# Optimization experiments

Measured on AMD Instinct MI355X. Metric: run time of the kernel, lower is better.

Reference implementation:

```python
import math
import jax
import jax.numpy as jnp
from jax import lax

D_MODEL = 2048
BATCH = 8
SEQ = 4096
DEPTH = 2

GRID_W = 64
CTX_LEN = 256
HEAD_DIM = 128
GROUP_WIDTH = 512
N_GROUPS = 4
MIX_WIDTH = N_GROUPS * GROUP_WIDTH
GQA_HEADS = 4
GQA_KV_HEADS = 2
DIFF_HEADS = 4
DIFF_QK_DIM = 64
DIFF_V_DIM = 128
WIN_HEADS = 4
WIN_KV_HEADS = 2
WINDOW = 128
MLA_HEADS = 4
MLA_Q_RANK = 512
MLA_KV_RANK = 256
MLA_NOPE = 128
MLA_ROPE = 64
MLA_V = 128
MLA_QK_DIM = MLA_NOPE + MLA_ROPE
D_FF = ((8 * D_MODEL + 3 * 256 - 1) // (3 * 256)) * 256
Q_BLOCK = 128
N_NBR = (WINDOW + Q_BLOCK - 1) // Q_BLOCK
BAND = (2 * N_NBR + 1) * Q_BLOCK
ROPE_BASE = 10000.0
NORM_EPS = 1e-6
NEG_INF = -1e30
IN_SPLITS = (
    GQA_HEADS * HEAD_DIM, GQA_KV_HEADS * HEAD_DIM, GQA_KV_HEADS * HEAD_DIM,
    DIFF_HEADS * 2 * DIFF_QK_DIM, DIFF_HEADS * 2 * DIFF_QK_DIM, DIFF_HEADS * DIFF_V_DIM,
    WIN_HEADS * HEAD_DIM, WIN_KV_HEADS * HEAD_DIM, WIN_KV_HEADS * HEAD_DIM,
    MLA_Q_RANK, MLA_KV_RANK, MLA_ROPE,
)
IN_COLS = sum(IN_SPLITS)


def rmsnorm(x, g):
    xf = x.astype(jnp.float32)
    y = xf * lax.rsqrt(jnp.mean(xf * xf, axis=-1, keepdims=True) + NORM_EPS)
    return (y * g.astype(jnp.float32)).astype(x.dtype)


def modulate(h, shift, scale):
    return h * (1.0 + scale) + shift


def softmax_f32(s):
    return jax.nn.softmax(s.astype(jnp.float32), axis=-1)


def axial_rope_tables(n_tokens, dim):
    rows = n_tokens // GRID_W
    row = jnp.broadcast_to(jnp.arange(rows)[:, None], (rows, GRID_W)).reshape(-1).astype(jnp.float32)
    col = jnp.broadcast_to(jnp.arange(GRID_W)[None, :], (rows, GRID_W)).reshape(-1).astype(jnp.float32)
    quarter = dim // 4
    inv_freq = ROPE_BASE ** (-jnp.arange(quarter, dtype=jnp.float32) / quarter)
    ang = jnp.concatenate([row[:, None] * inv_freq, col[:, None] * inv_freq], axis=-1)
    return jnp.cos(ang), jnp.sin(ang)


def apply_rope(x, rope):
    cos, sin = rope
    shape = (cos.shape[0],) + (1,) * (x.ndim - 3) + (cos.shape[1],)
    cos, sin = cos.reshape(shape), sin.reshape(shape)
    xf = x.astype(jnp.float32)
    half = x.shape[-1] // 2
    x1, x2 = xf[..., :half], xf[..., half:]
    return jnp.concatenate([x1 * cos - x2 * sin, x2 * cos + x1 * sin], axis=-1).astype(x.dtype)


def split_columns(y):
    offsets = []
    acc = 0
    for w in IN_SPLITS[:-1]:
        acc += w
        offsets.append(acc)
    return jnp.split(y, offsets, axis=-1)


def to_blocks(a):
    b, t = a.shape[:2]
    return jnp.moveaxis(a.reshape(b, t // Q_BLOCK, Q_BLOCK, *a.shape[2:]), 1, 0)


def from_blocks(a):
    nb, b = a.shape[:2]
    return jnp.moveaxis(a, 0, 1).reshape(b, nb * Q_BLOCK, *a.shape[3:])


def sweep_query_blocks(block_fn, *qs):
    return from_blocks(lax.map(block_fn, tuple(to_blocks(q) for q in qs)))


def dense_gqa(q, k, v, scale):
    def block(args):
        (qb,) = args
        s = jnp.einsum('bqgrd,bkgd->bgrqk', qb, k) * scale
        p = softmax_f32(s).astype(v.dtype)
        return jnp.einsum('bgrqk,bkge->bqgre', p, v)
    o = sweep_query_blocks(block, q)
    return o.reshape(o.shape[0], o.shape[1], -1)


def diff_attention(q1, q2, k1, k2, v, lam, scale):
    def block(args):
        q1b, q2b = args
        p1 = softmax_f32(jnp.einsum('bqhd,bkhd->bhqk', q1b, k1) * scale)
        p2 = softmax_f32(jnp.einsum('bqhd,bkhd->bhqk', q2b, k2) * scale)
        return jnp.einsum('bhqk,bkhe->bqhe', (p1 - lam * p2).astype(v.dtype), v)
    return sweep_query_blocks(block, q1, q2)


def sink_attention_block(qb, k, v, sink, scale, mask):
    s = jnp.einsum('bqgrd,bkgd->bgrqk', qb, k).astype(jnp.float32) * scale
    if mask is not None:
        s = jnp.where(mask, s, NEG_INF)
    sink_col = jnp.broadcast_to(sink.astype(jnp.float32)[None, :, :, None, None], s.shape[:-1] + (1,))
    p = softmax_f32(jnp.concatenate([s, sink_col], axis=-1))[..., :-1]
    return jnp.einsum('bgrqk,bkge->bqgre', p.astype(v.dtype), v)


def windowed_sink_attention(q, k, v, k_ctx, v_ctx, sink, scale):
    b, t = q.shape[:2]
    nb = t // Q_BLOCK
    pad = N_NBR * Q_BLOCK

    def band(a):
        ap = jnp.pad(a, ((0, 0), (pad, pad), (0, 0), (0, 0)))
        ab = ap.reshape(b, nb + 2 * N_NBR, Q_BLOCK, *a.shape[2:])
        banded = jnp.concatenate([ab[:, j:j + nb] for j in range(2 * N_NBR + 1)], axis=2)
        return jnp.moveaxis(banded, 1, 0)

    blk = jnp.arange(nb)[:, None, None]
    q_pos = blk * Q_BLOCK + jnp.arange(Q_BLOCK)[None, :, None]
    k_pos = (blk - N_NBR) * Q_BLOCK + jnp.arange(BAND)[None, None, :]
    band_mask = (jnp.abs(q_pos - k_pos) <= WINDOW) & (k_pos >= 0) & (k_pos < t)
    ctx_mask = jnp.ones((Q_BLOCK, k_ctx.shape[1]), dtype=bool)

    def block(args):
        qb, kb, vb, mb = args
        keys = jnp.concatenate([k_ctx, kb], axis=1)
        vals = jnp.concatenate([v_ctx, vb], axis=1)
        return sink_attention_block(qb, keys, vals, sink, scale, jnp.concatenate([ctx_mask, mb], axis=-1))

    o = from_blocks(lax.map(block, (to_blocks(q), band(k), band(v), band_mask)))
    return o.reshape(b, t, -1)


def mixer_gqa(q, k, v, qc, kc, vc, q_gain, k_gain, rope, need_ctx_out):
    rep = GQA_HEADS // GQA_KV_HEADS
    scale = HEAD_DIM ** -0.5

    def prep(q, k, v, rotate):
        b, t = q.shape[:2]
        q = rmsnorm(q.reshape(b, t, GQA_HEADS, HEAD_DIM), q_gain)
        k = rmsnorm(k.reshape(b, t, GQA_KV_HEADS, HEAD_DIM), k_gain)
        if rotate:
            q, k = apply_rope(q, rope), apply_rope(k, rope)
        return q.reshape(b, t, GQA_KV_HEADS, rep, HEAD_DIM), k, v.reshape(b, t, GQA_KV_HEADS, HEAD_DIM)

    q, k, v = prep(q, k, v, True)
    qc, kc, vc = prep(qc, kc, vc, False)
    out = dense_gqa(q, jnp.concatenate([kc, k], axis=1), jnp.concatenate([vc, v], axis=1), scale)
    out_c = dense_gqa(qc, kc, vc, scale) if need_ctx_out else None
    return out, out_c


def mixer_diff(q, k, v, qc, kc, vc, lq1, lk1, lq2, lk2, subln, lam_init, rope, need_ctx_out):
    scale = DIFF_QK_DIM ** -0.5
    f32 = jnp.float32
    lam = (jnp.exp(jnp.sum(lq1.astype(f32) * lk1.astype(f32)))
           - jnp.exp(jnp.sum(lq2.astype(f32) * lk2.astype(f32))) + lam_init)

    def prep(q, k, v, rotate):
        b, t = q.shape[:2]
        q = q.reshape(b, t, DIFF_HEADS, 2, DIFF_QK_DIM)
        k = k.reshape(b, t, DIFF_HEADS, 2, DIFF_QK_DIM)
        q1, q2, k1, k2 = q[:, :, :, 0], q[:, :, :, 1], k[:, :, :, 0], k[:, :, :, 1]
        if rotate:
            q1, q2, k1, k2 = (apply_rope(a, rope) for a in (q1, q2, k1, k2))
        return q1, q2, k1, k2, v.reshape(b, t, DIFF_HEADS, DIFF_V_DIM)

    def finish(o):
        o = rmsnorm(o, subln) * (1.0 - lam_init)
        return o.reshape(o.shape[0], o.shape[1], -1)

    q1, q2, k1, k2, v = prep(q, k, v, True)
    q1c, q2c, k1c, k2c, vc = prep(qc, kc, vc, False)
    out = diff_attention(q1, q2, jnp.concatenate([k1c, k1], axis=1), jnp.concatenate([k2c, k2], axis=1),
                         jnp.concatenate([vc, v], axis=1), lam, scale)
    out_c = finish(diff_attention(q1c, q2c, k1c, k2c, vc, lam, scale)) if need_ctx_out else None
    return finish(out), out_c


def mixer_window(q, k, v, qc, kc, vc, sinks, rope, need_ctx_out):
    rep = WIN_HEADS // WIN_KV_HEADS
    scale = HEAD_DIM ** -0.5
    sink = sinks.reshape(WIN_KV_HEADS, rep)

    def prep(q, k, v, rotate):
        b, t = q.shape[:2]
        q = q.reshape(b, t, WIN_HEADS, HEAD_DIM)
        k = k.reshape(b, t, WIN_KV_HEADS, HEAD_DIM)
        if rotate:
            q, k = apply_rope(q, rope), apply_rope(k, rope)
        return q.reshape(b, t, WIN_KV_HEADS, rep, HEAD_DIM), k, v.reshape(b, t, WIN_KV_HEADS, HEAD_DIM)

    q, k, v = prep(q, k, v, True)
    qc, kc, vc = prep(qc, kc, vc, False)
    out = windowed_sink_attention(q, k, v, kc, vc, sink, scale)
    out_c = None
    if need_ctx_out:
        oc = sink_attention_block(qc, kc, vc, sink, scale, None)
        out_c = oc.reshape(oc.shape[0], oc.shape[1], -1)
    return out, out_c


def mixer_mla(cq, ckv, kr, cqc, ckvc, krc, q_norm, w_uq, kv_norm, w_ukv, rope, need_ctx_out):
    scale = MLA_QK_DIM ** -0.5

    def prep(cq, ckv, kr, rotate):
        b, t = cq.shape[:2]
        q = (rmsnorm(cq, q_norm) @ w_uq).reshape(b, t, MLA_HEADS, MLA_QK_DIM)
        kv = (rmsnorm(ckv, kv_norm) @ w_ukv).reshape(b, t, MLA_HEADS, MLA_NOPE + MLA_V)
        q_nope, q_rot = q[..., :MLA_NOPE], q[..., MLA_NOPE:]
        k_nope, v = kv[..., :MLA_NOPE], kv[..., MLA_NOPE:]
        if rotate:
            q_rot, kr = apply_rope(q_rot, rope), apply_rope(kr, rope)
        k_rot = jnp.broadcast_to(kr[:, :, None, :], (b, t, MLA_HEADS, MLA_ROPE))
        q = jnp.concatenate([q_nope, q_rot], axis=-1).reshape(b, t, MLA_HEADS, 1, MLA_QK_DIM)
        return q, jnp.concatenate([k_nope, k_rot], axis=-1), v

    q, k, v = prep(cq, ckv, kr, True)
    qc, kc, vc = prep(cqc, ckvc, krc, False)
    out = dense_gqa(q, jnp.concatenate([kc, k], axis=1), jnp.concatenate([vc, v], axis=1), scale)
    out_c = dense_gqa(qc, kc, vc, scale) if need_ctx_out else None
    return out, out_c


def swiglu(h, w_gate, w_up, w_down):
    return (jax.nn.silu(h @ w_gate) * (h @ w_up)) @ w_down


def trunk_layer(x, ctx, mod_lat, mod_ctx, lp, ropes, lam_init, need_ctx_out):
    rope_hd, rope_diff, rope_mla = ropes
    m = jnp.split(mod_lat, 6, axis=-1)
    mc = jnp.split(mod_ctx, 6, axis=-1)
    h = modulate(rmsnorm(x, lp['norm_pre_mix']), m[0], m[1])
    hc = modulate(rmsnorm(ctx, lp['norm_pre_mix']), mc[0], mc[1])
    p = split_columns(h @ lp['w_in'])
    pc = split_columns(hc @ lp['w_in'])
# ... rest of the reference not shown
```

## Files before the change

### kernel.hip

```cpp
#include <hip/hip_runtime.h>
#include <hip/hip_cooperative_groups.h>
#include <cstdio>
#include <cmath>
namespace cg = cooperative_groups;

typedef unsigned short bf16_t;
typedef short bf16x8 __attribute__((ext_vector_type(8)));
typedef short s16x4 __attribute__((ext_vector_type(4)));
typedef float f32x2 __attribute__((ext_vector_type(2)));
typedef float f32x4 __attribute__((ext_vector_type(4)));
typedef float f32x16 __attribute__((ext_vector_type(16)));
typedef unsigned u32x2 __attribute__((ext_vector_type(2)));
typedef unsigned u32x4 __attribute__((ext_vector_type(4)));
#define LAS __attribute__((address_space(3)))

constexpr int NLAT = 32768, NCTX = 2048, NROWS = NLAT + NCTX, DM = 2048, SEQ = 4096, CTXL = 256, NB = 8;
constexpr int INC = 4416, LDP = 4608, DFF = 5632, LDQM = 768, LDKVM = 1024;
constexpr float EPS = 1e-6f;
constexpr int C_GQ = 0, C_GK = 512, C_GV = 768, C_DQ = 1024, C_DK = 1536, C_DV = 2048, C_WQ = 2560, C_WK = 3072, C_WV = 3328, C_MQ = 3584, C_MKV = 4096, C_MKR = 4352;

constexpr size_t al256(size_t x) { return (x + 255) / 256 * 256; }
constexpr size_t SZ_WIN = (size_t)LDP * DM * 2, SZ_WUQ = (size_t)768 * 512 * 2, SZ_WUKV = (size_t)1024 * 256 * 2, SZ_WOUT = (size_t)DM * DM * 2,
                 SZ_WGU = (size_t)2 * DFF * DM * 2, SZ_WDN = (size_t)DM * DFF * 2;
constexpr size_t OFF_WIN = 0, OFF_WUQ = OFF_WIN + SZ_WIN, OFF_WUKV = OFF_WUQ + SZ_WUQ, OFF_WOUT = OFF_WUKV + SZ_WUKV, OFF_WGU = OFF_WOUT + SZ_WOUT,
// ... 38 lines not shown
  v += shflx(v, 1, lane); v += shflx(v, 2, lane); v += shflx(v, 4, lane); v += shflx(v, 8, lane); v += shflx(v, 16, lane); return v; }


#define XB_TMO      128
#define XB_XCNT(j)  (256  + 64 * (j))
#define XB_XSUB(j)  (1280 + 64 * (j))
#define XB_XGEN(j)  (2304 + 64 * (j))
#define XB_TOP      3328
#define XB_TOPGEN   3392
#define XCD_BAR_WORDS 3456
#define XB_SPIN_CAP (1u << 18)
__device__ __forceinline__ unsigned xb_ld(unsigned* p)              { return __hip_atomic_load(p, __ATOMIC_RELAXED, __HIP_MEMORY_SCOPE_AGENT); }
__device__ __forceinline__ unsigned xb_add(unsigned* p, unsigned v) { return __hip_atomic_fetch_add(p, v, __ATOMIC_RELAXED, __HIP_MEMORY_SCOPE_AGENT); }
__device__ __forceinline__ unsigned xb_xcc_id() { return (unsigned)__builtin_amdgcn_s_getreg((3 << 11) | 20) & 0xFu; }
#define XB_SPIN(cond, bar) do { unsigned _sp = 0; while (cond) { __builtin_amdgcn_s_sleep(1); \
    if ((++_sp & 255u) == 0u) { if (xb_ld(&(bar)[XB_TMO])) break; if (_sp > XB_SPIN_CAP) { atomicAdd(&(bar)[XB_TMO], 1u); break; } } } } while (0)
struct XcdBarrier { unsigned* bar; unsigned x; volatile LAS unsigned* st; };
__device__ __forceinline__ XcdBarrier xcd_barrier_post(unsigned* bar, volatile LAS unsigned* st) {
  XcdBarrier b; b.bar = bar; b.x = (unsigned)__builtin_amdgcn_readfirstlane((int)xb_xcc_id()); b.st = st;
  if (threadIdx.x == 0) (void)xb_add(&bar[XB_XCNT(b.x)], 1u);
  return b;
}
__device__ __forceinline__ void xcd_barrier_complete(unsigned* bar, unsigned x, unsigned& nloc, unsigned& nx) {
  const unsigned G = gridDim.x * gridDim.y * gridDim.z;
  unsigned sum, cnt, mine, sp = 0u;
  for (;;) {
    sum = 0u; cnt = 0u; mine = 0u;
#pragma unroll
    for (unsigned j = 0; j < 16; ++j) { const unsigned c = xb_ld(&bar[XB_XCNT(j)]); sum += c; cnt += (c > 0u) ? 1u : 0u; mine = (j == x) ? c : mine; }
    if (sum == G) break;
    __builtin_amdgcn_s_sleep(1);
    if ((++sp & 255u) == 0u) { if (xb_ld(&bar[XB_TMO])) break; if (sp > XB_SPIN_CAP) { atomicAdd(&bar[XB_TMO], 1u); break; } }
  }
  nloc = mine > 0u ? mine : 1u; nx = cnt > 0u ? cnt : 1u;
}
__device__ __forceinline__ void xcd_barrier(const XcdBarrier& b) {
  asm volatile("s_waitcnt vmcnt(0)" ::: "memory");
  __syncthreads();
  if (threadIdx.x == 0) {
    unsigned* bar = b.bar;
    const unsigned bx = (unsigned)__builtin_amdgcn_readfirstlane((int)xb_xcc_id());
    __builtin_amdgcn_s_waitcnt(0);
    unsigned nloc = b.st[0], nx = b.st[1];
    if (nloc == 0u) { xcd_barrier_complete(bar, bx, nloc, nx); b.st[0] = nloc; b.st[1] = nx; }
    const unsigned old = xb_add(&bar[XB_XSUB(bx)], 1u);
    const unsigned gen = old / nloc;
    if (old + 1u == (gen + 1u) * nloc) {
      __builtin_amdgcn_fence(__ATOMIC_RELEASE, "agent");
      asm volatile("s_waitcnt vmcnt(0)" ::: "memory");
      const unsigned og = xb_add(&bar[XB_TOP], 1u);
      const unsigned tg = og / nx;
      if (og + 1u == (tg + 1u) * nx) xb_add(&bar[XB_TOPGEN], 1u);
      else XB_SPIN(xb_ld(&bar[XB_TOPGEN]) == tg, bar);
      __builtin_amdgcn_fence(__ATOMIC_ACQUIRE, "agent");
      xb_add(&bar[XB_XGEN(bx)], 1u);
      asm volatile("s_waitcnt vmcnt(0)" ::: "memory");
    } else {
      XB_SPIN(xb_ld(&bar[XB_XGEN(bx)]) == gen, bar);
      __builtin_amdgcn_fence(__ATOMIC_ACQUIRE, "agent");
      asm volatile("s_waitcnt vmcnt(0)" ::: "memory");
    }
  }
  __syncthreads();
}

namespace pg8 {
constexpr int BM = 256, BK = 64, HALF = 128, HTB = HALF * BK * 2, STAGE_BYTES = 8 * HTB, NXCD = 8, WGM = 8;
__device__ __forceinline__ int lds_byte(int r, int c) { const int st = (r >> 4) * 2 + (c >> 5), rr = r & 15, cc = c & 31, ob = rr * 64 + cc * 2; return st * 1024 + (ob ^ (((ob >> 9) & 1) << 5)); }
__device__ __forceinline__ void stage_rc(int b, int& R, int& C) { const int st = b / 1024, sb = b % 1024, swz = sb ^ (((sb >> 9) & 1) << 5); R = (st >> 1) * 16 + swz / 64; C = (st & 1) * 32 + (swz % 64) / 2; }
__device__ __forceinline__ int perm32(int rho) { const int n = rho >> 4, i = rho & 15; return 8 * (i >> 2) + 4 * n + (i & 3); }
struct Unit { int pm, pn; };
struct Gemm { const bf16_t* A; const bf16_t* Bt; int M, N, K, lda; };
struct StaticOrder {
  int nM, nN, nwg, G, c;
  __device__ void init(int M, int N, int G_, int c_) { nM = M / BM; nN = N / BM; nwg = nM * nN; G = G_; c = c_; }
  __device__ bool next(int i, Unit& u) const {
    const long L = (long)i * G + c; if (L >= nwg) return false;
    int wgid = (int)L; { const int q = nwg / NXCD, r = nwg % NXCD, xcd = wgid % NXCD, off = wgid / NXCD; wgid = (xcd < r ? xcd * (q + 1) : r * (q + 1) + (xcd - r) * q) + off; }
    const int nig = WGM * nN, gid = wgid / nig, fm = gid * WGM, gsz = (nM - fm) < WGM ? (nM - fm) : WGM;
    u.pm = fm + ((wgid % nig) % gsz); u.pn = (wgid % nig) / gsz; return true;
  }
};
struct EpiBf16 {
  bf16_t* O; int ldc;
  __device__ __forceinline__ void operator()(const f32x4 (&acc)[2][2][4][2], const Unit& u, int wr, int wc, int fr, int fq) const {
    const int row0 = u.pm * BM + wr * 64 + fr, col0 = u.pn * BM + wc * 32 + 8 * fq;
#pragma unroll
    for (int ai = 0; ai < 2; ++ai)
#pragma unroll
      for (int m = 0; m < 4; ++m) { bf16_t* rowp = O + (size_t)(row0 + ai * HALF + m * 16) * ldc + col0;
#pragma unroll
        for (int bj = 0; bj < 2; ++bj) { const f32x4 v0 = acc[ai][bj][m][0], v1 = acc[ai][bj][m][1];
          u32x4 w; w.x = cvtpk(v0[0], v0[1]); w.y = cvtpk(v0[2], v0[3]); w.z = cvtpk(v1[0], v1[1]); w.w = cvtpk(v1[2], v1[3]);
          *(u32x4*)(rowp + bj * HALF) = w; } }
  }
};
__device__ __forceinline__ float swiglu1(float g, float u) { return g * __builtin_amdgcn_rcpf(1.0f + __builtin_amdgcn_exp2f(-1.4426950408889634f * g)) * u; }
struct EpiSwiGLU {
  bf16_t* O; int ldc;
  __device__ __forceinline__ void operator()(const f32x4 (&acc)[2][2][4][2], const Unit& u, int wr, int wc, int fr, int fq) const {
    const int row0 = u.pm * BM + wr * 64 + fr, col0 = u.pn * HALF + wc * 32 + 8 * fq;
#pragma unroll
    for (int ai = 0; ai < 2; ++ai)
#pragma unroll
      for (int m = 0; m < 4; ++m) { bf16_t* rowp = O + (size_t)(row0 + ai * HALF + m * 16) * ldc + col0;
        const f32x4 g0 = acc[ai][0][m][0], g1 = acc[ai][0][m][1], u0 = acc[ai][1][m][0], u1 = acc[ai][1][m][1];
        u32x4 w; w.x = cvtpk(swiglu1(g0[0], u0[0]), swiglu1(g0[1], u0[1])); w.y = cvtpk(swiglu1(g0[2], u0[2]), swiglu1(g0[3], u0[3]));
        w.z = cvtpk(swiglu1(g1[0], u1[0]), swiglu1(g1[1], u1[1])); w.w = cvtpk(swiglu1(g1[2], u1[2]), swiglu1(g1[3], u1[3]));
        *(u32x4*)rowp = w; }
  }
};

template <class Epi>
__device__ __forceinline__ void gemm_phase(LAS unsigned char* lds, const Gemm g, const StaticOrder& S, const Epi& E) {
  int tid = threadIdx.x; asm volatile("" : "+v"(tid));
  const int wid = __builtin_amdgcn_readfirstlane(tid >> 6), lane = tid & 63, wr = wid >> 2, wc = wid & 3, fr = lane & 15, fq = lane >> 4;
  const int K = g.K, nt = K / BK, lda = g.lda;
  unsigned voffA[2], voffB[2];
#pragma unroll
  for (int i = 0; i < 2; ++i) { int R, C; stage_rc(tid * 16 + i * 8192, R, C); const int Rb = (R & ~31) + perm32(R & 31);
    voffA[i] = (unsigned)(R * lda + C) * 2u; voffB[i] = (unsigned)(Rb * K + C) * 2u; }
  const size_t kstep = (size_t)(BK * 2);
  const size_t hstepA = (size_t)HALF * lda * 2, tstepA = 2 * hstepA;
  const size_t hstepB = (size_t)HALF * K * 2, tstepB = 2 * hstepB;
  const unsigned ldsw = (unsigned)wid * 1024u;
  const int aoff = lds_byte(wr * 64 + fr, fq * 8), boff = lds_byte(wc * 32 + fr, fq * 8);
#define PG8_SA(b, h) (((b) * 2 + (h)) * HTB)
#define PG8_SB(b, h) ((4 + (b) * 2 + (h)) * HTB)
#define PG8_STAGE(bufoff, gbase, voff) do { _Pragma("unroll") for (int _i = 0; _i < 2; ++_i) \
    __builtin_amdgcn_global_load_lds((const unsigned*)((const char*)(gbase) + (voff)[_i]), (LAS unsigned*)(lds + (bufoff) + ldsw + _i * 8192), 16, 0, 0); } while (0)
#define PG8_LDA(dst, b, h) do { _Pragma("unroll") for (int m = 0; m < 4; ++m) _Pragma("unroll") for (int k = 0; k < 2; ++k) dst[m][k] = *(const LAS bf16x8*)(lds + PG8_SA(b, h) + aoff + m * 2048 + k * 1024); } while (0)
#define PG8_LDB(dst, b, h) do { _Pragma("unroll") for (int n = 0; n < 2; ++n) _Pragma("unroll") for (int k = 0; k < 2; ++k) dst[n][k] = *(const LAS bf16x8*)(lds + PG8_SB(b, h) + boff + n * 2048 + k * 1024); } while (0)
#define PG8_MMA(ai, bj, At, Bt) do { __builtin_amdgcn_s_setprio(1); _Pragma("unroll") for (int m = 0; m < 4; ++m) _Pragma("unroll") for (int n = 0; n < 2; ++n) _Pragma("unroll") for (int k = 0; k < 2; ++k) \
    acc[ai][bj][m][n] = __builtin_amdgcn_mfma_f32_16x16x32_bf16(Bt[n][k], At[m][k], acc[ai][bj][m][n], 0, 0, 0); __builtin_amdgcn_s_setprio(0); } while (0)
#define PG8_WAIT_V(n) asm volatile("s_waitcnt vmcnt(" #n ")" ::: "memory")
#define PG8_WAIT_L(n) asm volatile("s_waitcnt lgkmcnt(" #n ")" ::: "memory")
#define PG8_BAR __builtin_amdgcn_s_barrier()
#define PG8_SCHED __builtin_amdgcn_sched_barrier(0)
  Unit cur, nxt; int ui = 0;
  if (!S.next(0, cur)) return;
  f32x4 acc[2][2][4][2];
#pragma unroll
  for (int a = 0; a < 2; ++a)
#pragma unroll
    for (int b = 0; b < 2; ++b)
#pragma unroll
      for (int m = 0; m < 4; ++m)
#pragma unroll
        for (int n = 0; n < 2; ++n) acc[a][b][m][n] = (f32x4){0.f, 0.f, 0.f, 0.f};
  bf16x8 At[4][2], B0[2][2], B1[2][2];
  const char* cA = (const char*)g.A + (size_t)cur.pm * tstepA; const char* cB = (const char*)g.Bt + (size_t)cur.pn * tstepB;
  PG8_STAGE(PG8_SB(0, 0), cB, voffB); PG8_STAGE(PG8_SA(0, 0), cA, voffA); PG8_STAGE(PG8_SB(0, 1), cB + hstepB, voffB); PG8_STAGE(PG8_SA(0, 1), cA + hstepA, voffA);
  if (wr == 1) PG8_BAR;
  PG8_WAIT_V(4); PG8_BAR;
  PG8_STAGE(PG8_SB(1, 0), cB + kstep, voffB); PG8_STAGE(PG8_SA(1, 0), cA + kstep, voffA); PG8_STAGE(PG8_SB(1, 1), cB + hstepB + kstep, voffB);
  PG8_WAIT_V(6); PG8_BAR;
  for (;;) {
    const bool has_next = S.next(ui + 1, nxt);
    const char* nA = has_next ? (const char*)g.A + (size_t)nxt.pm * tstepA : cA; const char* nB = has_next ? (const char*)g.Bt + (size_t)nxt.pn * tstepB : cB;
    for (int t = 0; t < nt; t += 2) {
      const bool last = (t == nt - 2);
      const char* a1 = cA + (size_t)(t + 1) * kstep;
      const char* a2 = last ? nA : cA + (size_t)(t + 2) * kstep; const char* b2 = last ? nB : cB + (size_t)(t + 2) * kstep;
      const char* a3 = a2 + kstep; const char* b3 = b2 + kstep;
      PG8_LDB(B0, 0, 0); PG8_SCHED; PG8_LDA(At, 0, 0); PG8_STAGE(PG8_SA(1, 1), a1 + hstepA, voffA);
      PG8_WAIT_L(8); PG8_BAR; PG8_WAIT_L(0); PG8_MMA(0, 0, At, B0); PG8_BAR; PG8_SCHED;
      PG8_LDB(B1, 0, 1); PG8_STAGE(PG8_SB(0, 0), b2, voffB);
      PG8_BAR; PG8_WAIT_L(0); PG8_MMA(0, 1, At, B1); PG8_BAR;
      PG8_LDA(At, 0, 1); PG8_STAGE(PG8_SA(0, 0), a2, voffA);
      PG8_BAR; PG8_WAIT_L(0); PG8_MMA(1, 0, At, B0); PG8_BAR; PG8_SCHED;
      PG8_STAGE(PG8_SB(0, 1), b2 + hstepB, voffB);
      PG8_WAIT_V(6); PG8_BAR; PG8_MMA(1, 1, At, B1); PG8_BAR;
      PG8_LDB(B0, 1, 0); PG8_SCHED; PG8_LDA(At, 1, 0); PG8_STAGE(PG8_SA(0, 1), a2 + hstepA, voffA);
      PG8_WAIT_L(8); PG8_BAR; PG8_WAIT_L(0); PG8_MMA(0, 0, At, B0); PG8_BAR; PG8_SCHED;
      PG8_LDB(B1, 1, 1); PG8_STAGE(PG8_SB(1, 0), b3, voffB);
      PG8_BAR; PG8_WAIT_L(0); PG8_MMA(0, 1, At, B1); PG8_BAR;
      PG8_LDA(At, 1, 1); PG8_STAGE(PG8_SA(1, 0), a3, voffA);
      PG8_BAR; PG8_WAIT_L(0); PG8_MMA(1, 0, At, B0); PG8_BAR; PG8_SCHED;
      PG8_STAGE(PG8_SB(1, 1), b3 + hstepB, voffB);
      PG8_WAIT_V(6); PG8_BAR; PG8_MMA(1, 1, At, B1); PG8_BAR;
    }
    E(acc, cur, wr, wc, fr, fq);
    if (!has_next) break;
#pragma unroll
    for (int a = 0; a < 2; ++a)
#pragma unroll
      for (int b = 0; b < 2; ++b)
#pragma unroll
        for (int m = 0; m < 4; ++m)
#pragma unroll
          for (int n = 0; n < 2; ++n) acc[a][b][m][n] = (f32x4){0.f, 0.f, 0.f, 0.f};
    cur = nxt; cA = nA; cB = nB; ++ui;
  }
  PG8_WAIT_V(0);
  if (wr == 0) PG8_BAR;
  PG8_BAR;
#undef PG8_SA
#undef PG8_SB
#undef PG8_STAGE
#undef PG8_LDA
#undef PG8_LDB
#undef PG8_MMA
#undef PG8_WAIT_V
#undef PG8_WAIT_L
#undef PG8_BAR
#undef PG8_SCHED
}
}

constexpr size_t SHM_V = 64 * 128 * 2;
#define SBAR() __builtin_amdgcn_sched_barrier(0)
__device__ __forceinline__ int crow(int r, int hi) { return (r & 3) + 8 * (r >> 2) + 4 * hi; }
__device__ __forceinline__ void partialSM(f32x16& p0, f32x16& p1, float& m_reg, float& mn, float& alpha, float C, float thrs) {
  float pmax = p0[0];
#pragma unroll
  for (int r = 1; r < 16; ++r) pmax = fmaxf(pmax, p0[r]);
#pragma unroll
  for (int r = 0; r < 16; ++r) pmax = fmaxf(pmax, p1[r]);
  { auto rr = __builtin_amdgcn_permlane32_swap(__float_as_uint(pmax), __float_as_uint(pmax), false, false);
    pmax = fmaxf(__uint_as_float(rr[0]), __uint_as_float(rr[1])); }
  if (__builtin_expect(__all(pmax - m_reg <= thrs), 1)) { mn = m_reg; alpha = 1.f; }
  else { mn = fmaxf(m_reg, pmax); alpha = __builtin_amdgcn_exp2f((m_reg - mn) * C); m_reg = mn; }
  float mnC = -mn * C;
#pragma unroll
  for (int r = 0; r < 16; ++r) p0[r] = fmaf(p0[r], C, mnC);
#pragma unroll
  for (int r = 0; r < 16; ++r) p1[r] = fmaf(p1[r], C, mnC);
#pragma unroll
  for (int r = 0; r < 16; ++r) p0[r] = __builtin_amdgcn_exp2f(p0[r]);
}
__device__ __forceinline__ void finishSM(f32x16& p0, f32x16& p1, float alpha, float& l_reg, bf16x8& pa0, bf16x8& pa1, bf16x8& pa2, bf16x8& pa3) {
#pragma unroll
  for (int r = 0; r < 16; ++r) p1[r] = __builtin_amdgcn_exp2f(p1[r]);
  float ps = 0;
#pragma unroll
  for (int r = 0; r < 16; ++r) ps += p0[r];
#pragma unroll
  for (int r = 0; r < 16; ++r) ps += p1[r];
  { auto rr = __builtin_amdgcn_permlane32_swap(__float_as_uint(ps), __float_as_uint(ps), false, false);
    ps = __uint_as_float(rr[0]) + __uint_as_float(rr[1]); }
  l_reg = l_reg * alpha + ps;
#define PK4(P, BASE, OUT) do { unsigned a0 = cvtpk(P[BASE + 0], P[BASE + 1]), a1 = cvtpk(P[BASE + 2], P[BASE + 3]);   \
    unsigned b0 = cvtpk(P[BASE + 4], P[BASE + 5]), b1 = cvtpk(P[BASE + 6], P[BASE + 7]);                              \
    auto r0 = __builtin_amdgcn_permlane32_swap(a0, b0, false, false); auto r1 = __builtin_amdgcn_permlane32_swap(a1, b1, false, false); \
    u32x4 w = {r0[0], r1[0], r0[1], r1[1]}; OUT = *reinterpret_cast<bf16x8*>(&w); } while (0)
  PK4(p0, 0, pa0); PK4(p0, 8, pa1); PK4(p1, 0, pa2); PK4(p1, 8, pa3);
#undef PK4
}
template <int DQK> __device__ __forceinline__ int kswz(int row, int colB) { return row * (DQK * 2) + (colB ^ ((row & 7) << 4)); }
template <int DQK>
__device__ __forceinline__ void qkt(f32x16& p0, f32x16& p1, const char* Ks, const bf16x8* qr, int r32, int hi) {
  p0 = f32x16{}; p1 = f32x16{};
#pragma unroll
  for (int d0 = 0; d0 < DQK / 16; ++d0) { int cb = (d0 * 16 + hi * 8) * 2;
    bf16x8 b0 = *reinterpret_cast<const bf16x8*>(Ks + kswz<DQK>(r32, cb));
    bf16x8 b1 = *reinterpret_cast<const bf16x8*>(Ks + kswz<DQK>(32 + r32, cb));
    p0 = __builtin_amdgcn_mfma_f32_32x32x16_bf16(b0, qr[d0], p0, 0, 0, 0);
    p1 = __builtin_amdgcn_mfma_f32_32x32x16_bf16(b1, qr[d0], p1, 0, 0, 0); }
}
__device__ __forceinline__ int v_st(int k, int c) { const int kk = (k & ~0xC) | ((k & 4) << 1) | ((k & 8) >> 1); return ((kk >> 3) * 4 + (c >> 5)) * 512 + ((kk & 7) * 32 + (c & 31)) * 2; }
__device__ __forceinline__ int v_rd_base(int lane) { return ((lane & 3) << 3) | (((lane >> 2) & 3) << 6) | (((lane >> 4) & 1) << 5) | (((lane >> 5) & 1) << 8); }
constexpr int v_rd_off(int d0, int ks, int half) { return d0 * 512 + ks * 4096 + half * 2048; }
template <int OFF> __device__ __forceinline__ s16x4 tr_read(int vb) {
  s16x4 r; asm volatile("ds_read_b64_tr_b16 %0, %1 offset:%2" : "=&v"(r) : "v"(vb), "i"(OFF) : "memory"); return r;
}
template <int D0> __device__ __forceinline__ void pv_one(f32x16& od, int vb, bf16x8 pa0, bf16x8 pa1, bf16x8 pa2, bf16x8 pa3) {
  const s16x4 l0 = tr_read<v_rd_off(D0, 0, 0)>(vb), h0 = tr_read<v_rd_off(D0, 0, 1)>(vb), l1 = tr_read<v_rd_off(D0, 1, 0)>(vb), h1 = tr_read<v_rd_off(D0, 1, 1)>(vb);
  const s16x4 l2 = tr_read<v_rd_off(D0, 2, 0)>(vb), h2 = tr_read<v_rd_off(D0, 2, 1)>(vb), l3 = tr_read<v_rd_off(D0, 3, 0)>(vb), h3 = tr_read<v_rd_off(D0, 3, 1)>(vb);
  asm volatile("s_waitcnt lgkmcnt(0)" ::: "memory"); SBAR();
#define PK(L, H) (bf16x8){L[0], L[1], L[2], L[3], H[0], H[1], H[2], H[3]}
  od = __builtin_amdgcn_mfma_f32_32x32x16_bf16(pa0, PK(l0, h0), od, 0, 0, 0);
  od = __builtin_amdgcn_mfma_f32_32x32x16_bf16(pa1, PK(l1, h1), od, 0, 0, 0);
  od = __builtin_amdgcn_mfma_f32_32x32x16_bf16(pa2, PK(l2, h2), od, 0, 0, 0);
  od = __builtin_amdgcn_mfma_f32_32x32x16_bf16(pa3, PK(l3, h3), od, 0, 0, 0);
#undef PK
}
__device__ __forceinline__ void pv_d0(f32x16* o, int vb, bf16x8 pa0, bf16x8 pa1, bf16x8 pa2, bf16x8 pa3) {
  pv_one<0>(o[0], vb, pa0, pa1, pa2, pa3); pv_one<1>(o[1], vb, pa0, pa1, pa2, pa3); pv_one<2>(o[2], vb, pa0, pa1, pa2, pa3); pv_one<3>(o[3], vb, pa0, pa1, pa2, pa3);
}
// ... 7 lines not shown
  float C, thrs;
  bf16_t* O; int ldo;
  float* tmp;
  float lam, postmul; const float* subln;
  float sinkl2;
  int q0, kstart;
  const float* rc; const float* rs; int tq0;
  const float* qgain;
};
template <int DQK, int MODE, int SDEPTH, int QT>
__device__ __forceinline__ void attn_unit(const AttnArgs& a, char* lds) {
  constexpr int SHM_K = 64 * DQK * 2;
  constexpr int NLD = (DQK == 64 ? 3 : (DQK == 128 ? 4 : 5));
  int tid = threadIdx.x; asm volatile("" : "+v"(tid));
  const int wid = tid >> 6, lane = tid & 63, r32 = lane & 31, hi = lane >> 5;
  char* V_lds = lds; char* K_lds = lds + 2 * SHM_V;
  float* wsl = (float*)(lds + 2 * SHM_V + 2 * SHM_K) + wid * 64; float* li_l = wsl; float* al_l = wsl + 32;
  float m_reg = -1e30f, l_reg = 0; f32x16 o[4] = {}; bf16x8 qr[DQK / 16];
  const float C = a.C, thrs = a.thrs;
  const bf16_t* Qw = a.Q + (size_t)(wid * 32 + r32) * a.ldq + hi * 8;
#pragma unroll
  for (int d0 = 0; d0 < DQK / 16; ++d0) qr[d0] = *reinterpret_cast<const bf16x8*>(Qw + d0 * 16);
  if constexpr (QT == 1) {
    float ss = 0.f;
#pragma unroll
    for (int d0 = 0; d0 < 8; ++d0) { const u32x4 w = *reinterpret_cast<u32x4*>(&qr[d0]);
#pragma unroll
      for (int e = 0; e < 4; ++e) { const float lo = bflo(w[e]), hh = bfhi(w[e]); ss += lo * lo + hh * hh; } }
    ss += shflx(ss, 32, lane);
    const float rstd = rsqrtf(ss * (1.0f / 128.0f) + EPS);
#pragma unroll
    for (int d0 = 0; d0 < 8; ++d0) { const float* gp = a.qgain + d0 * 16 + hi * 8; const f32x4 g0 = *(const f32x4*)gp, g1 = *(const f32x4*)(gp + 4);
      const u32x4 w = *reinterpret_cast<u32x4*>(&qr[d0]); u32x4 y;
      y.x = cvtpk(bflo(w.x) * rstd * g0[0], bfhi(w.x) * rstd * g0[1]); y.y = cvtpk(bflo(w.y) * rstd * g0[2], bfhi(w.y) * rstd * g0[3]);
      y.z = cvtpk(bflo(w.z) * rstd * g1[0], bfhi(w.z) * rstd * g1[1]); y.w = cvtpk(bflo(w.w) * rstd * g1[2], bfhi(w.w) * rstd * g1[3]);
      qr[d0] = *reinterpret_cast<bf16x8*>(&y); }
  }
  if constexpr (QT != 0) {
    if (a.tq0 >= 0) {
      constexpr int RB = (DQK == 192) ? 8 : 0, RH = (DQK == 128) ? 64 : 32;
      const int t = a.tq0 + wid * 32 + r32;
#pragma unroll
      for (int g = 0; g < RH / 16; ++g) {
        const float* cp = a.rc + (size_t)t * RH + g * 16 + hi * 8; const float* sp = a.rs + (size_t)t * RH + g * 16 + hi * 8;
        const f32x4 c0 = *(const f32x4*)cp, c1 = *(const f32x4*)(cp + 4), s0 = *(const f32x4*)sp, s1 = *(const f32x4*)(sp + 4);
        const u32x4 xa = *reinterpret_cast<u32x4*>(&qr[RB + g]), xb = *reinterpret_cast<u32x4*>(&qr[RB + g + RH / 16]);
        u32x4 ya, yb;
#pragma unroll
        for (int w = 0; w < 4; ++w) {
          const float cl = w < 2 ? c0[2 * w] : c1[2 * w - 4], ch = w < 2 ? c0[2 * w + 1] : c1[2 * w - 3];
          const float sl = w < 2 ? s0[2 * w] : s1[2 * w - 4], sh = w < 2 ? s0[2 * w + 1] : s1[2 * w - 3];
          const float x1l = bflo(xa[w]), x1h = bfhi(xa[w]), x2l = bflo(xb[w]), x2h = bfhi(xb[w]);
          ya[w] = cvtpk(x1l * cl - x2l * sl, x1h * ch - x2h * sh);
          yb[w] = cvtpk(x2l * cl + x1l * sl, x2h * ch + x1h * sh);
        }
        qr[RB + g] = *reinterpret_cast<bf16x8*>(&ya); qr[RB + g + RH / 16] = *reinterpret_cast<bf16x8*>(&yb);
      }
    }
  }
  const int sr = tid >> 4, sc = (tid & 15) * 8, vst0 = v_st(sr, sc), vst1 = v_st(32 + sr, sc);
  const int kr = tid >> 3, kc = (tid & 7) * 8;
  const int vb0 = (int)(uintptr_t)V_lds + v_rd_base(lane);
  struct { bf16x8 vs0, vs1, ks0, ks1, ks2; } sr_[SDEPTH];
#define KROW(j) ((j) < 4 ? a.crow0 + (j) * 64 : a.lrow0 + ((j) - 4) * 64)
  const unsigned voV = (unsigned)(sr * a.ldv + sc) * 2u, voK = (DQK == 64) ? (unsigned)(kr * a.ldk + kc) * 2u : (unsigned)(sr * a.ldk + sc) * 2u, voK2 = (DQK == 192) ? (unsigned)(kr * a.ldk2 + kc) * 2u : 0u;
#define SLOAD(i, j) do { const int rb_ = __builtin_amdgcn_readfirstlane(KROW(j)); \
    const char* vb_ = (const char*)a.V + (size_t)rb_ * a.ldv * 2; const char* kb_ = (const char*)a.K + (size_t)rb_ * a.ldk * 2; \
    sr_[i].vs0 = *(const bf16x8*)(vb_ + voV); sr_[i].vs1 = *(const bf16x8*)(vb_ + (size_t)a.ldv * 64 + voV); \
    if constexpr (DQK == 64) { sr_[i].ks0 = *(const bf16x8*)(kb_ + voK); } \
    else { sr_[i].ks0 = *(const bf16x8*)(kb_ + voK); sr_[i].ks1 = *(const bf16x8*)(kb_ + (size_t)a.ldk * 64 + voK); } \
    if constexpr (DQK == 192) { sr_[i].ks2 = *(const bf16x8*)((const char*)a.K2 + (size_t)rb_ * a.ldk2 * 2 + voK2); } } while (0)
#define SWRITE(b, i) do { *(bf16x8*)(V_lds + (b) * SHM_V + vst0) = sr_[i].vs0; *(bf16x8*)(V_lds + (b) * SHM_V + vst1) = sr_[i].vs1; \
    if constexpr (DQK == 64) { *(bf16x8*)(K_lds + (b) * SHM_K + kswz<DQK>(kr, kc * 2)) = sr_[i].ks0; } \
    else { *(bf16x8*)(K_lds + (b) * SHM_K + kswz<DQK>(sr, sc * 2)) = sr_[i].ks0; *(bf16x8*)(K_lds + (b) * SHM_K + kswz<DQK>(32 + sr, sc * 2)) = sr_[i].ks1; } \
    if constexpr (DQK == 192) { *(bf16x8*)(K_lds + (b) * SHM_K + kswz<DQK>(kr, (128 + kc) * 2)) = sr_[i].ks2; } } while (0)
#define SWAIT() do { if constexpr (SDEPTH == 2) asm volatile("s_waitcnt vmcnt(%0)" :: "n"(NLD) : "memory"); else asm volatile("s_waitcnt vmcnt(0)" ::: "memory"); } while (0)
#define RESC(al) do { if (__any((al) < 1.f)) { if (hi == 0) al_l[r32] = (al); asm volatile("s_waitcnt lgkmcnt(0)" ::: "memory"); \
    _Pragma("unroll") for (int d = 0; d < 4; ++d) _Pragma("unroll") for (int r = 0; r < 16; ++r) o[d][r] *= al_l[crow(r, hi)]; } } while (0)
#define MASK(P0, P1, j) do { if constexpr (MODE == 3) { if ((j) >= 4) { const int dq_ = a.kstart + ((j) - 4) * 64 - (a.q0 + wid * 32 + r32); \
    _Pragma("unroll") for (int r = 0; r < 16; ++r) { const int d0_ = dq_ + crow(r, hi), d1_ = d0_ + 32; \
      if (d0_ > 128 || d0_ < -128) P0[r] = -1e30f; if (d1_ > 128 || d1_ < -128) P1[r] = -1e30f; } } } } while (0)
  f32x16 pA0, pA1, pB0, pB1; float mnA, mnB, alA, alB; bf16x8 pa0, pa1, pa2, pa3; const int NT = a.NT;
  constexpr int SE = 0, SO = SDEPTH - 1;
  if constexpr (SDEPTH == 2) {
    SLOAD(SE, 0); SLOAD(SO, 1); SWAIT(); SWRITE(0, SE); if (2 < NT) SLOAD(SE, 2); __syncthreads();
    qkt<DQK>(pA0, pA1, K_lds, qr, r32, hi); MASK(pA0, pA1, 0); partialSM(pA0, pA1, m_reg, mnA, alA, C, thrs);
    SWAIT(); SWRITE(1, SO); __syncthreads();
  } else {
    SLOAD(SE, 0); asm volatile("s_waitcnt vmcnt(0)" ::: "memory"); SWRITE(0, SE); SLOAD(SO, 1); __syncthreads();
    qkt<DQK>(pA0, pA1, K_lds, qr, r32, hi); MASK(pA0, pA1, 0); partialSM(pA0, pA1, m_reg, mnA, alA, C, thrs);
    SWAIT(); SWRITE(1, SO); __syncthreads();
  }
  for (int j = 1; j + 1 < NT; j += 2) {
    SBAR(); qkt<DQK>(pB0, pB1, K_lds + SHM_K, qr, r32, hi); MASK(pB0, pB1, j);
    finishSM(pA0, pA1, alA, l_reg, pa0, pa1, pa2, pa3); SBAR();
    if constexpr (SDEPTH == 2) { SLOAD(SO, j + 2); } else { SLOAD(SE, j + 1); } SBAR();
    pv_d0(o, vb0, pa0, pa1, pa2, pa3); partialSM(pB0, pB1, m_reg, mnB, alB, C, thrs);
    __syncthreads(); SWAIT(); SWRITE(0, SE);
    RESC(alB); __syncthreads();
    SBAR(); qkt<DQK>(pA0, pA1, K_lds, qr, r32, hi); MASK(pA0, pA1, j + 1);
    finishSM(pB0, pB1, alB, l_reg, pa0, pa1, pa2, pa3); SBAR();
    if constexpr (SDEPTH == 2) { if (j + 3 < NT) SLOAD(SE, j + 3); } else { SLOAD(SO, j + 2); } SBAR();
    pv_d0(o, vb0 + (int)SHM_V, pa0, pa1, pa2, pa3); partialSM(pA0, pA1, m_reg, mnA, alA, C, thrs);
    __syncthreads(); SWAIT(); SWRITE(1, SO);
    RESC(alA); __syncthreads();
  }
  SBAR(); qkt<DQK>(pB0, pB1, K_lds + SHM_K, qr, r32, hi); MASK(pB0, pB1, NT - 1);
  finishSM(pA0, pA1, alA, l_reg, pa0, pa1, pa2, pa3); SBAR();
  pv_d0(o, vb0, pa0, pa1, pa2, pa3); partialSM(pB0, pB1, m_reg, mnB, alB, C, thrs);
  __syncthreads(); RESC(alB);
  finishSM(pB0, pB1, alB, l_reg, pa0, pa1, pa2, pa3); SBAR();
  pv_d0(o, vb0 + (int)SHM_V, pa0, pa1, pa2, pa3);
  if constexpr (MODE == 3) l_reg += __builtin_amdgcn_exp2f(a.sinkl2 - m_reg * C);
  if (hi == 0) li_l[r32] = l_reg; asm volatile("s_waitcnt lgkmcnt(0)" ::: "memory");
  float rli[16];
#pragma unroll
  for (int r = 0; r < 16; ++r) rli[r] = __builtin_amdgcn_rcpf(li_l[crow(r, hi)]);
  char* R = lds + 61440 + wid * 8704;
  if constexpr (MODE == 0 || MODE == 3) __syncthreads();
  if constexpr (MODE == 2) {
    float g[4];
#pragma unroll
    for (int d0 = 0; d0 < 4; ++d0) g[d0] = a.subln[d0 * 32 + r32] * a.postmul;
#pragma unroll
    for (int r = 0; r < 16; ++r) { char* Rr = R + crow(r, hi) * 272 + r32 * 2;
      float v[4], ss = 0.f;
#pragma unroll
      for (int d0 = 0; d0 < 4; ++d0) { const float o1 = __uint_as_float((unsigned)(*(const unsigned short*)(Rr + d0 * 64)) << 16); v[d0] = o1 - a.lam * (o[d0][r] * rli[r]); ss += v[d0] * v[d0]; }
      ss = half_sum32(ss, lane);
      const float rstd = rsqrtf(ss * (1.0f / 128.0f) + EPS);
#pragma unroll
      for (int d0 = 0; d0 < 4; ++d0) *(unsigned short*)(Rr + d0 * 64) = (unsigned short)(cvtpk(v[d0] * rstd * g[d0], 0.f) & 0xffffu); }
  } else {
#pragma unroll
    for (int r = 0; r < 16; ++r) { char* Rr = R + crow(r, hi) * 272 + r32 * 2;
#pragma unroll
      for (int d0 = 0; d0 < 4; ++d0) *(unsigned short*)(Rr + d0 * 64) = (unsigned short)(cvtpk(o[d0][r] * rli[r], 0.f) & 0xffffu); }
  }
  if constexpr (MODE != 1) {
    asm volatile("s_waitcnt lgkmcnt(0)" ::: "memory");
    bf16_t* Ow = a.O + (size_t)(wid * 32) * a.ldo;
#pragma unroll
    for (int i = 0; i < 8; ++i) { const int c = i * 64 + lane, row = c >> 4, cc = c & 15;
      const u32x4 w = *(const u32x4*)(R + row * 272 + cc * 16);
      *(u32x4*)(Ow + (size_t)row * a.ldo + cc * 8) = w; }
  }
  __syncthreads();
#undef KROW
#undef SLOAD
#undef SWRITE
#undef SWAIT
#undef RESC
#undef MASK
}

struct TJob { const float* src; const float* src2; bf16_t* dst; int K, Nsrc, Nd, mode; };
__device__ __forceinline__ TJob tjob(const Params& p, int l, int m) {
  char* W = p.ws + WS_W + (size_t)l * SZ_WL; TJob j; j.src2 = nullptr; j.mode = 0;
  switch (m) {
    case 0: j.src = p.in[10] + (size_t)l * DM * INC; j.dst = (bf16_t*)(W + OFF_WIN); j.K = DM; j.Nsrc = INC; j.Nd = LDP; break;
    case 1: j.src = p.in[20] + (size_t)l * 512 * 768; j.dst = (bf16_t*)(W + OFF_WUQ); j.K = 512; j.Nsrc = 768; j.Nd = 768; break;
    case 2: j.src = p.in[22] + (size_t)l * 256 * 1024; j.dst = (bf16_t*)(W + OFF_WUKV); j.K = 256; j.Nsrc = 1024; j.Nd = 1024; break;
    case 3: j.src = p.in[23] + (size_t)l * DM * DM; j.dst = (bf16_t*)(W + OFF_WOUT); j.K = DM; j.Nsrc = DM; j.Nd = DM; break;
    case 4: j.src = p.in[24] + (size_t)l * DM * DFF; j.src2 = p.in[25] + (size_t)l * DM * DFF; j.dst = (bf16_t*)(W + OFF_WGU); j.K = DM; j.Nsrc = DFF; j.Nd = 2 * DFF; j.mode = 1; break;
    default: j.src = p.in[26] + (size_t)l * DFF * DM; j.dst = (bf16_t*)(W + OFF_WDN); j.K = DFF; j.Nsrc = DM; j.Nd = DM; break;
  }
  return j;
}
__device__ __forceinline__ void ttile(const TJob& j, int tn, int tk, float* tl) {
  const int tid = otid(), k = tid >> 3, n8 = (tid & 7) * 8, n0 = tn * 64, k0 = tk * 256;
  const float* s = j.src; int scol = n0;
  if (j.mode == 1) { const int pn = n0 >> 8, r = n0 & 255; s = (r < 128) ? j.src : j.src2; scol = pn * 128 + (r & 127); }
  f32x4 va[4], vb[4];
  const bool nz = (j.mode == 1 || n0 < j.Nsrc);
#pragma unroll
// ... 358 lines not shown
```

Measured before the change: 9.567 ms.

## Overlap epilogue stores with next tile prefetch in persistent GEMM and restructure attention prologue

The persistent GEMM now issues the last A-half stage load at the end of each k-iteration pair and before the loop, not at the start of the next one. This lets that prefetch overlap the epilogue of the previous output tile. The first vmcnt wait of each new tile is relaxed by the epilogue's store count (NST) so the epilogue's global stores do not force a stall. It also computes the second staged-load offset as a base plus a 64-row stride, which saves registers, and recomputes wave/lane indices for the epilogue. The attention prologue is reordered so the first QK^T and softmax run before the next K/V tiles are loaded, a different overlap of load and compute. The relaxed waitcnt accounting is delicate and could be wrong if the store counts do not match.

```diff
diff --git a/kernel.hip b/kernel.hip
--- a/kernel.hip
+++ b/kernel.hip
@@ -144,6 +144,7 @@
   }
 };
 struct EpiBf16 {
+  static constexpr int NST = 16;
   bf16_t* O; int ldc;
   __device__ __forceinline__ void operator()(const f32x4 (&acc)[2][2][4][2], const Unit& u, int wr, int wc, int fr, int fq) const {
     const int row0 = u.pm * BM + wr * 64 + fr, col0 = u.pn * BM + wc * 32 + 8 * fq;
@@ -159,6 +160,7 @@
 };
 __device__ __forceinline__ float swiglu1(float g, float u) { return g * __builtin_amdgcn_rcpf(1.0f + __builtin_amdgcn_exp2f(-1.4426950408889634f * g)) * u; }
 struct EpiSwiGLU {
+  static constexpr int NST = 8;
   bf16_t* O; int ldc;
   __device__ __forceinline__ void operator()(const f32x4 (&acc)[2][2][4][2], const Unit& u, int wr, int wc, int fr, int fq) const {
     const int row0 = u.pm * BM + wr * 64 + fr, col0 = u.pn * HALF + wc * 32 + 8 * fq;
@@ -178,19 +180,23 @@
   int tid = threadIdx.x; asm volatile("" : "+v"(tid));
   const int wid = __builtin_amdgcn_readfirstlane(tid >> 6), lane = tid & 63, wr = wid >> 2, wc = wid & 3, fr = lane & 15, fq = lane >> 4;
   const int K = g.K, nt = K / BK, lda = g.lda;
-  unsigned voffA[2], voffB[2];
-#pragma unroll
-  for (int i = 0; i < 2; ++i) { int R, C; stage_rc(tid * 16 + i * 8192, R, C); const int Rb = (R & ~31) + perm32(R & 31);
-    voffA[i] = (unsigned)(R * lda + C) * 2u; voffB[i] = (unsigned)(Rb * K + C) * 2u; }
+  unsigned voffA, voffB;
+  { int R, C; stage_rc(tid * 16, R, C); const int Rb = (R & ~31) + perm32(R & 31);
+    voffA = (unsigned)(R * lda + C) * 2u; voffB = (unsigned)(Rb * K + C) * 2u; }
+  const size_t r64A = (size_t)64 * lda * 2, r64B = (size_t)64 * K * 2;
   const size_t kstep = (size_t)(BK * 2);
   const size_t hstepA = (size_t)HALF * lda * 2, tstepA = 2 * hstepA;
   const size_t hstepB = (size_t)HALF * K * 2, tstepB = 2 * hstepB;
   const unsigned ldsw = (unsigned)wid * 1024u;
   const int aoff = lds_byte(wr * 64 + fr, fq * 8), boff = lds_byte(wc * 32 + fr, fq * 8);
+#define PG8_R64_voffA r64A
+#define PG8_R64_voffB r64B
 #define PG8_SA(b, h) (((b) * 2 + (h)) * HTB)
 #define PG8_SB(b, h) ((4 + (b) * 2 + (h)) * HTB)
-#define PG8_STAGE(bufoff, gbase, voff) do { _Pragma("unroll") for (int _i = 0; _i < 2; ++_i) \
-    __builtin_amdgcn_global_load_lds((const unsigned*)((const char*)(gbase) + (voff)[_i]), (LAS unsigned*)(lds + (bufoff) + ldsw + _i * 8192), 16, 0, 0); } while (0)
+#define PG8_STAGE(bufoff, gbase, voff) do { \
+    __builtin_amdgcn_global_load_lds((const unsigned*)((const char*)(gbase) + (voff)), (LAS unsigned*)(lds + (bufoff) + ldsw), 16, 0, 0); \
+    __builtin_amdgcn_global_load_lds((const unsigned*)((const char*)(gbase) + PG8_R64(voff) + (voff)), (LAS unsigned*)(lds + (bufoff) + ldsw + 8192), 16, 0, 0); } while (0)
+#define PG8_R64(voff) PG8_R64_##voff
 #define PG8_LDA(dst, b, h) do { _Pragma("unroll") for (int m = 0; m < 4; ++m) _Pragma("unroll") for (int k = 0; k < 2; ++k) dst[m][k] = *(const LAS bf16x8*)(lds + PG8_SA(b, h) + aoff + m * 2048 + k * 1024); } while (0)
 #define PG8_LDB(dst, b, h) do { _Pragma("unroll") for (int n = 0; n < 2; ++n) _Pragma("unroll") for (int k = 0; k < 2; ++k) dst[n][k] = *(const LAS bf16x8*)(lds + PG8_SB(b, h) + boff + n * 2048 + k * 1024); } while (0)
 #define PG8_MMA(ai, bj, At, Bt) do { __builtin_amdgcn_s_setprio(1); _Pragma("unroll") for (int m = 0; m < 4; ++m) _Pragma("unroll") for (int n = 0; n < 2; ++n) _Pragma("unroll") for (int k = 0; k < 2; ++k) \
@@ -217,22 +223,23 @@
   PG8_WAIT_V(4); PG8_BAR;
   PG8_STAGE(PG8_SB(1, 0), cB + kstep, voffB); PG8_STAGE(PG8_SA(1, 0), cA + kstep, voffA); PG8_STAGE(PG8_SB(1, 1), cB + hstepB + kstep, voffB);
   PG8_WAIT_V(6); PG8_BAR;
+  PG8_STAGE(PG8_SA(1, 1), cA + kstep + hstepA, voffA);
   for (;;) {
     const bool has_next = S.next(ui + 1, nxt);
     const char* nA = has_next ? (const char*)g.A + (size_t)nxt.pm * tstepA : cA; const char* nB = has_next ? (const char*)g.Bt + (size_t)nxt.pn * tstepB : cB;
     for (int t = 0; t < nt; t += 2) {
       const bool last = (t == nt - 2);
-      const char* a1 = cA + (size_t)(t + 1) * kstep;
       const char* a2 = last ? nA : cA + (size_t)(t + 2) * kstep; const char* b2 = last ? nB : cB + (size_t)(t + 2) * kstep;
       const char* a3 = a2 + kstep; const char* b3 = b2 + kstep;
-      PG8_LDB(B0, 0, 0); PG8_SCHED; PG8_LDA(At, 0, 0); PG8_STAGE(PG8_SA(1, 1), a1 + hstepA, voffA);
+      PG8_LDB(B0, 0, 0); PG8_SCHED; PG8_LDA(At, 0, 0);
       PG8_WAIT_L(8); PG8_BAR; PG8_WAIT_L(0); PG8_MMA(0, 0, At, B0); PG8_BAR; PG8_SCHED;
       PG8_LDB(B1, 0, 1); PG8_STAGE(PG8_SB(0, 0), b2, voffB);
       PG8_BAR; PG8_WAIT_L(0); PG8_MMA(0, 1, At, B1); PG8_BAR;
       PG8_LDA(At, 0, 1); PG8_STAGE(PG8_SA(0, 0), a2, voffA);
       PG8_BAR; PG8_WAIT_L(0); PG8_MMA(1, 0, At, B0); PG8_BAR; PG8_SCHED;
       PG8_STAGE(PG8_SB(0, 1), b2 + hstepB, voffB);
-      PG8_WAIT_V(6); PG8_BAR; PG8_MMA(1, 1, At, B1); PG8_BAR;
+      if ((ui | t) != 0 && t == 0) asm volatile("s_waitcnt vmcnt(%0)" :: "n"(6 + Epi::NST) : "memory"); else PG8_WAIT_V(6);
+      PG8_BAR; PG8_MMA(1, 1, At, B1); PG8_BAR;
       PG8_LDB(B0, 1, 0); PG8_SCHED; PG8_LDA(At, 1, 0); PG8_STAGE(PG8_SA(0, 1), a2 + hstepA, voffA);
       PG8_WAIT_L(8); PG8_BAR; PG8_WAIT_L(0); PG8_MMA(0, 0, At, B0); PG8_BAR; PG8_SCHED;
       PG8_LDB(B1, 1, 1); PG8_STAGE(PG8_SB(1, 0), b3, voffB);
@@ -241,8 +248,10 @@
       PG8_BAR; PG8_WAIT_L(0); PG8_MMA(1, 0, At, B0); PG8_BAR; PG8_SCHED;
       PG8_STAGE(PG8_SB(1, 1), b3 + hstepB, voffB);
       PG8_WAIT_V(6); PG8_BAR; PG8_MMA(1, 1, At, B1); PG8_BAR;
-    }
-    E(acc, cur, wr, wc, fr, fq);
+      PG8_STAGE(PG8_SA(1, 1), a3 + hstepA, voffA);
+    }
+    { int t2 = tid; asm volatile("" : "+v"(t2));
+      const int w2 = t2 >> 6, l2 = t2 & 63; E(acc, cur, w2 >> 2, w2 & 3, l2 & 15, l2 >> 4); }
     if (!has_next) break;
 #pragma unroll
     for (int a = 0; a < 2; ++a)
@@ -257,6 +266,9 @@
   PG8_WAIT_V(0);
   if (wr == 0) PG8_BAR;
   PG8_BAR;
+#undef PG8_R64
+#undef PG8_R64_voffA
+#undef PG8_R64_voffB
 #undef PG8_SA
 #undef PG8_SB
 #undef PG8_STAGE
@@ -430,15 +442,10 @@
       if (d0_ > 128 || d0_ < -128) P0[r] = -1e30f; if (d1_ > 128 || d1_ < -128) P1[r] = -1e30f; } } } } while (0)
   f32x16 pA0, pA1, pB0, pB1; float mnA, mnB, alA, alB; bf16x8 pa0, pa1, pa2, pa3; const int NT = a.NT;
   constexpr int SE = 0, SO = SDEPTH - 1;
-  if constexpr (SDEPTH == 2) {
-    SLOAD(SE, 0); SLOAD(SO, 1); SWAIT(); SWRITE(0, SE); if (2 < NT) SLOAD(SE, 2); __syncthreads();
-    qkt<DQK>(pA0, pA1, K_lds, qr, r32, hi); MASK(pA0, pA1, 0); partialSM(pA0, pA1, m_reg, mnA, alA, C, thrs);
-    SWAIT(); SWRITE(1, SO); __syncthreads();
-  } else {
-    SLOAD(SE, 0); asm volatile("s_waitcnt vmcnt(0)" ::: "memory"); SWRITE(0, SE); SLOAD(SO, 1); __syncthreads();
-    qkt<DQK>(pA0, pA1, K_lds, qr, r32, hi); MASK(pA0, pA1, 0); partialSM(pA0, pA1, m_reg, mnA, alA, C, thrs);
-    SWAIT(); SWRITE(1, SO); __syncthreads();
-  }
+  SLOAD(SE, 0); asm volatile("s_waitcnt vmcnt(0)" ::: "memory"); SWRITE(0, SE); __syncthreads();
+  qkt<DQK>(pA0, pA1, K_lds, qr, r32, hi); MASK(pA0, pA1, 0); partialSM(pA0, pA1, m_reg, mnA, alA, C, thrs);
+  SLOAD(SO, 1); if constexpr (SDEPTH == 2) { if (2 < NT) SLOAD(SE, 2); }
+  SWAIT(); SWRITE(1, SO); __syncthreads();
   for (int j = 1; j + 1 < NT; j += 2) {
     SBAR(); qkt<DQK>(pB0, pB1, K_lds + SHM_K, qr, r32, hi); MASK(pB0, pB1, j);
     finishSM(pA0, pA1, alA, l_reg, pa0, pa1, pa2, pa3); SBAR();
```

Result: no change. 9.478 ms (-0.9%).
